# Kernel tuning notes

Hardware: AMD Instinct MI355X
Metric: run time of the kernel (lower is better)

The kernel has to match this reference:

```python
import math
import jax, jax.numpy as jnp
from jax import lax

D_MODEL = 1024
BATCH = 32
SEQ = 256
DEPTH = 4
DEC_BATCH = 8
DEC_SEQ = 4096
PAST_LEN = 256

GRID_W = 64
HEAD_DIM = 64
GQA_HEADS = 8
GQA_KV_HEADS = 2
GQA_GROUP = GQA_HEADS // GQA_KV_HEADS
GQA_WIDTH = GQA_HEADS * HEAD_DIM
CONV_WIDTH = D_MODEL // 4
DIFF_HEADS = 4
DIFF_QK_DIM = 32
DIFF_V_DIM = 2 * DIFF_QK_DIM
DIFF_WIDTH = DIFF_HEADS * DIFF_V_DIM
MIX_WIDTH = GQA_WIDTH + CONV_WIDTH + DIFF_WIDTH
IN_SIZES = (GQA_WIDTH, GQA_KV_HEADS * HEAD_DIM, GQA_KV_HEADS * HEAD_DIM,
            CONV_WIDTH, CONV_WIDTH, CONV_WIDTH,
            DIFF_HEADS * 2 * DIFF_QK_DIM, DIFF_HEADS * 2 * DIFF_QK_DIM, DIFF_WIDTH)
IN_WIDTH = sum(IN_SIZES)
D_FF = 2816
CONV_W = 3
Q_BLOCK = 128
ROPE_THETA = 10000.0
NORM_EPS = 1e-6
N_MOD = 6


def rms_norm(x, g):
    xf = x.astype(jnp.float32)
    y = xf * lax.rsqrt(jnp.mean(xf * xf, axis=-1, keepdims=True) + NORM_EPS)
    return (y * g.astype(jnp.float32)).astype(x.dtype)


def split_cols(z, sizes):
    out, s = [], 0
    for n in sizes:
        out.append(z[..., s:s + n])
        s += n
    return out


def dwconv3(x, w, b):
    t = x.shape[1]
    xp = jnp.pad(x, ((0, 0), (1, 1), (0, 0)))
    return xp[:, :t] * w[0] + xp[:, 1:t + 1] * w[1] + xp[:, 2:] * w[2] + b


def axial_rope_tables(n_rows, dim):
    row = jnp.repeat(jnp.arange(n_rows), GRID_W).astype(jnp.float32)
    col = jnp.tile(jnp.arange(GRID_W), n_rows).astype(jnp.float32)
    nf = dim // 4
    freqs = ROPE_THETA ** (-jnp.arange(nf, dtype=jnp.float32) / nf)
    ar = row[:, None] * freqs[None, :]
    ac = col[:, None] * freqs[None, :]
    ang = jnp.concatenate([ar, ar, ac, ac], axis=-1)
    return jnp.cos(ang), jnp.sin(ang)


def apply_rope(x, cos, sin):
    d = x.shape[-1]
    xr = x.reshape(*x.shape[:-1], 2, 2, d // 4)
    rot = jnp.stack([-xr[..., 1, :], xr[..., 0, :]], axis=-2).reshape(x.shape)
    bshape = (1, x.shape[1]) + (1,) * (x.ndim - 3) + (d,)
    return (x * cos.reshape(bshape) + rot * sin.reshape(bshape)).astype(x.dtype)


def over_query_blocks(fn, q):
    b, t = q.shape[:2]
    nb = t // Q_BLOCK
    qb = jnp.moveaxis(q.reshape(b, nb, Q_BLOCK, *q.shape[2:]), 1, 0)
    out = lax.map(fn, qb)
    return jnp.moveaxis(out, 0, 1).reshape(b, t, *out.shape[3:])


def gqa_attend(q, k, v):
    b, t = q.shape[:2]
    q5 = q.reshape(b, t, GQA_KV_HEADS, GQA_GROUP, HEAD_DIM)
    scale = HEAD_DIM ** -0.5

    def blk(qb):
        s = jnp.einsum('bqkgd,bskd->bkgqs', qb, k).astype(jnp.float32) * scale
        p = jax.nn.softmax(s, axis=-1).astype(v.dtype)
        return jnp.einsum('bkgqs,bskd->bqkgd', p, v)

    return over_query_blocks(blk, q5).reshape(b, t, GQA_WIDTH)


def diff_attend(q, k, v, lam):
    scale = DIFF_QK_DIM ** -0.5

    def blk(qb):
        s = jnp.einsum('bqhcd,bshcd->bhcqs', qb, k).astype(jnp.float32) * scale
        p = jax.nn.softmax(s, axis=-1)
        a = (p[:, :, 0] - lam * p[:, :, 1]).astype(v.dtype)
        return jnp.einsum('bhqs,bshd->bqhd', a, v)

    return over_query_blocks(blk, q)


def trunk_layer(x, cond, lam_init, rope, ctx, w_mod, b_mod, norm1_g, w_in, gqa_qn_g, gqa_kn_g,
                conv_w, conv_b, diff_qn_g, diff_kn_g, diff_lambda, diff_subln_g, w_out,
                norm2_g, ffn_up, ffn_conv_w, ffn_conv_b, ffn_down):
    b, t = x.shape[:2]
    mods = (jax.nn.silu(cond) @ w_mod + b_mod).reshape(cond.shape[0], 1, N_MOD, D_MODEL)
    sh1, sc1, g1, sh2, sc2, g2 = [mods[:, :, i] for i in range(N_MOD)]

    h = rms_norm(x, norm1_g) * (1 + sc1) + sh1
    z = h @ w_in
    qg, kg, vg, cb, cc, cu, qd, kd, vd = split_cols(z, IN_SIZES)
    qg = rms_norm(qg.reshape(b, t, GQA_HEADS, HEAD_DIM), gqa_qn_g)
    kg = rms_norm(kg.reshape(b, t, GQA_KV_HEADS, HEAD_DIM), gqa_kn_g)
    vg = vg.reshape(b, t, GQA_KV_HEADS, HEAD_DIM)
    qd = rms_norm(qd.reshape(b, t, DIFF_HEADS, 2, DIFF_QK_DIM), diff_qn_g)
    kd = rms_norm(kd.reshape(b, t, DIFF_HEADS, 2, DIFF_QK_DIM), diff_kn_g)
    vd = vd.reshape(b, t, DIFF_HEADS, DIFF_V_DIM)
    own = (kg, vg, kd, vd)

    if rope is None:
        kg_all, vg_all, kd_all, vd_all = kg, vg, kd, vd
    else:
        cos64, sin64, cos32, sin32 = rope
        qg = apply_rope(qg, cos64, sin64)
        qd = apply_rope(qd, cos32, sin32)
        ck_g, cv_g, ck_d, cv_d = ctx
        kg_all = jnp.concatenate([apply_rope(kg, cos64, sin64), ck_g.astype(kg.dtype)], axis=1)
        vg_all = jnp.concatenate([vg, cv_g.astype(vg.dtype)], axis=1)
        kd_all = jnp.concatenate([apply_rope(kd, cos32, sin32), ck_d.astype(kd.dtype)], axis=1)
        vd_all = jnp.concatenate([vd, cv_d.astype(vd.dtype)], axis=1)

    o_g = gqa_attend(qg, kg_all, vg_all)
    o_c = cb * dwconv3(cc * cu, conv_w, conv_b)
    lf = diff_lambda.astype(jnp.float32)
    lam = jnp.exp(jnp.sum(lf[0] * lf[1])) - jnp.exp(jnp.sum(lf[2] * lf[3])) + lam_init
    o_d = diff_attend(qd, kd_all, vd_all, lam)
    o_d = (rms_norm(o_d, diff_subln_g) * (1.0 - lam_init)).reshape(b, t, DIFF_WIDTH)
    x = x + g1 * (jnp.concatenate([o_g, o_c, o_d], axis=-1) @ w_out)

    h = rms_norm(x, norm2_g) * (1 + sc2) + sh2
    a, u = jnp.split(h @ ffn_up, 2, axis=-1)
    f = jax.nn.silu(dwconv3(a, ffn_conv_w, ffn_conv_b)) * u
    x = x + g2 * (f @ ffn_down)
    return x, own


def setup_inputs(seed: int = 0) -> dict:
    key = jax.random.key(seed)
    ks = jax.random.split(key, 32)
    f32 = jnp.float32
    nrm = lambda k, shape, s: jax.random.normal(k, shape, f32) * s
    return {
        'x_prompt': nrm(ks[0], (BATCH, SEQ, D_MODEL), 1.0),
        'x_sample': nrm(ks[1], (DEC_BATCH, DEC_SEQ, D_MODEL), 1.0),
        'cache_gqa_k': nrm(ks[2], (DEC_BATCH, DEPTH, PAST_LEN, GQA_KV_HEADS, HEAD_DIM), 1.0),
        'cache_gqa_v': nrm(ks[3], (DEC_BATCH, DEPTH, PAST_LEN, GQA_KV_HEADS, HEAD_DIM), 1.0),
        'cache_diff_k': nrm(ks[4], (DEC_BATCH, DEPTH, PAST_LEN, DIFF_HEADS, 2, DIFF_QK_DIM), 1.0),
        'cache_diff_v': nrm(ks[5], (DEC_BATCH, DEPTH, PAST_LEN, DIFF_HEADS, DIFF_V_DIM), 1.0),
        'c': nrm(ks[6], (DEC_BATCH, D_MODEL), 1.0),
        'c_ctx': nrm(ks[7], (D_MODEL,), 1.0),
        'w_mod': nrm(ks[8], (DEPTH, D_MODEL, N_MOD * D_MODEL), 0.5 * D_MODEL ** -0.5),
        'b_mod': nrm(ks[9], (DEPTH, N_MOD * D_MODEL), 0.01),
        'norm1_g': 1.0 + nrm(ks[10], (DEPTH, D_MODEL), 0.02),
        'w_in': nrm(ks[11], (DEPTH, D_MODEL, IN_WIDTH), D_MODEL ** -0.5),
        'gqa_qn_g': 1.0 + nrm(ks[12], (DEPTH, HEAD_DIM), 0.02),
        'gqa_kn_g': 1.0 + nrm(ks[13], (DEPTH, HEAD_DIM), 0.02),
        'conv_w': nrm(ks[14], (DEPTH, CONV_W, CONV_WIDTH), CONV_W ** -0.5),
        'conv_b': nrm(ks[15], (DEPTH, CONV_WIDTH), 0.01),
        'diff_qn_g': 1.0 + nrm(ks[16], (DEPTH, DIFF_QK_DIM), 0.02),
        'diff_kn_g': 1.0 + nrm(ks[17], (DEPTH, DIFF_QK_DIM), 0.02),
        'diff_lambda': nrm(ks[18], (DEPTH, 4, DIFF_QK_DIM), 0.1),
        'diff_subln_g': 1.0 + nrm(ks[19], (DEPTH, DIFF_V_DIM), 0.02),
        'w_out': nrm(ks[20], (DEPTH, MIX_WIDTH, D_MODEL), MIX_WIDTH ** -0.5),
        'norm2_g': 1.0 + nrm(ks[21], (DEPTH, D_MODEL), 0.02),
        'ffn_up': nrm(ks[22], (DEPTH, D_MODEL, 2 * D_FF), D_MODEL ** -0.5),
        'ffn_conv_w': nrm(ks[23], (DEPTH, CONV_W, D_FF), CONV_W ** -0.5),
        'ffn_conv_b': nrm(ks[24], (DEPTH, D_FF), 0.01),
        'ffn_down': nrm(ks[25], (DEPTH, D_FF, D_MODEL), D_FF ** -0.5),
    }


def reference(x_prompt, x_sample, cache_gqa_k, cache_gqa_v, cache_diff_k, cache_diff_v, c, c_ctx,
              w_mod, b_mod, norm1_g, w_in, gqa_qn_g, gqa_kn_g, conv_w, conv_b, diff_qn_g,
              diff_kn_g, diff_lambda, diff_subln_g, w_out, norm2_g, ffn_up, ffn_conv_w,
              ffn_conv_b, ffn_down):
    def layer_weights(l):
        return (w_mod[l], b_mod[l], norm1_g[l], w_in[l], gqa_qn_g[l], gqa_kn_g[l], conv_w[l],
                conv_b[l], diff_qn_g[l], diff_kn_g[l], diff_lambda[l], diff_subln_g[l], w_out[l],
                norm2_g[l], ffn_up[l], ffn_conv_w[l], ffn_conv_b[l], ffn_down[l])

    xp = x_prompt
    cond_ctx = c_ctx[None, :]
    ks_g, vs_g, ks_d, vs_d = [], [], [], []
    for l in range(DEPTH):
        lam_init = 0.8 - 0.6 * math.exp(-0.3 * l)
        xp, (kg, vg, kd, vd) = trunk_layer(xp, cond_ctx, lam_init, None, None, *layer_weights(l))
        ks_g.append(kg)
        vs_g.append(vg)
        ks_d.append(kd)
        vs_d.append(vd)
    new_gqa_k = jnp.stack(ks_g, axis=1)
    new_gqa_v = jnp.stack(vs_g, axis=1)
    new_diff_k = jnp.stack(ks_d, axis=1)
    new_diff_v = jnp.stack(vs_d, axis=1)

    n_rows = x_sample.shape[1] // GRID_W
    cos64, sin64 = axial_rope_tables(n_rows, HEAD_DIM)
    cos32, sin32 = axial_rope_tables(n_rows, DIFF_QK_DIM)
    rope = (cos64, sin64, cos32, sin32)
    xs = x_sample
    for l in range(DEPTH):
        lam_init = 0.8 - 0.6 * math.exp(-0.3 * l)
        ctx = (cache_gqa_k[:, l], cache_gqa_v[:, l], cache_diff_k[:, l], cache_diff_v[:, l])
        xs, _ = trunk_layer(xs, c, lam_init, rope, ctx, *layer_weights(l))

    return (xp, xs, new_gqa_k, new_gqa_v, new_diff_k, new_diff_v)
```

## Files before the change

### kernel.hip

```cpp
#include <hip/hip_runtime.h>
#include <hip/hip_cooperative_groups.h>
#include <cstdio>
#include <cstdint>
#include <cmath>
namespace cg = cooperative_groups;

#define LAS __attribute__((address_space(3)))
#define GAS __attribute__((address_space(1)))
typedef unsigned short bf16_t;
typedef short bf16x8 __attribute__((ext_vector_type(8)));
typedef short s16x4 __attribute__((ext_vector_type(4)));
typedef float f32x4 __attribute__((ext_vector_type(4)));
typedef float f32x16 __attribute__((ext_vector_type(16)));
typedef unsigned u32x4 __attribute__((ext_vector_type(4)));
typedef unsigned u32x2 __attribute__((ext_vector_type(2)));
typedef float f32x2 __attribute__((ext_vector_type(2)));
typedef __bf16 bf16x2_t __attribute__((ext_vector_type(2)));

__device__ __forceinline__ unsigned cvtpk(float lo, float hi) { f32x2 v = {lo, hi}; bf16x2_t b = __builtin_convertvector(v, bf16x2_t); return __builtin_bit_cast(unsigned, b); }
__device__ __forceinline__ int opaque_tid() { int t = threadIdx.x; asm volatile("" : "+v"(t)); return t; }
__device__ __forceinline__ float bf2f(unsigned short u) { return __uint_as_float(((unsigned)u) << 16); }

constexpr int DM = 1024, DEPTH = 4, NCOND = 9;
constexpr int M_CTX = 8192, M_ALL = 40960, NTM = 160;
// ... 7 lines not shown
constexpr size_t MiB = 1u << 20;
constexpr size_t WS_MODS = 1 * MiB;
constexpr size_t WS_MISC = 2 * MiB;
constexpr size_t WS_EDGE = 3 * MiB;
constexpr size_t EDGE_ELEMS = (size_t)NTM * 2 * DFF;
constexpr size_t WS_WIN = 16 * MiB;
constexpr size_t WS_WOUT = 34 * MiB;
constexpr size_t WS_WUP = 42 * MiB;
constexpr size_t WS_WDN = 86 * MiB;
constexpr size_t WS_XN = 108 * MiB;
constexpr size_t WS_U = 188 * MiB;
constexpr size_t WS_QG = WS_U, WS_QD = WS_QG + (size_t)M_ALL * 512 * 2, WS_KG = WS_QD + (size_t)M_ALL * 256 * 2;
constexpr size_t KROWS = 8192 + 8 * SLAT;
constexpr size_t WS_VG = WS_KG + KROWS * 128 * 2, WS_KD = WS_VG + KROWS * 128 * 2, WS_VD = WS_KD + KROWS * 256 * 2;
constexpr size_t WS_CB = WS_VD + KROWS * 256 * 2, WS_PB = WS_CB + (size_t)M_ALL * 256 * 2, WS_UEND = WS_PB + (size_t)M_ALL * 256 * 2;
constexpr size_t WS_END = WS_U + (size_t)M_ALL * DFF * 2;
static_assert(WS_UEND <= WS_END, "union");
constexpr int MI_LAM = 0, MI_R64C = 64, MI_R64S = MI_R64C + 1024, MI_R32C = MI_R64S + 1024, MI_R32S = MI_R32C + 512;

constexpr int RING_BYTES = 131072, XCH_OFF = RING_BYTES, MISC_OFF = RING_BYTES + 4096, LDS_BYTES = RING_BYTES + 4096 + 256;
constexpr size_t WS_CTL = 0, CTL_ZERO_BYTES = 65536;

struct TileInfo {
    int lat, seq, t0, ci, S; long R;
    __device__ __forceinline__ TileInfo(int pm) {
        if (pm < 32) { lat = 0; seq = pm; t0 = 0; ci = 0; S = 256; R = 256L * pm; }
        else { const int b = (pm - 32) >> 4; lat = 1; seq = b; t0 = ((pm - 32) & 15) * 256; ci = 1 + b; S = SLAT; R = 8192L + (long)SLAT * b; }
    }
};

namespace pg8 {
constexpr int BM = 256, BK = 64, HALF = 128, HTB = HALF * BK * 2, NXCD = 8, WGM = 8;
// ... 492 lines not shown
}

constexpr int NSLOT=3, SLOTB=8192;
constexpr int LDS_K=0, LDS_V=NSLOT*SLOTB, LDS_WS=2*NSLOT*SLOTB, LDS_OST=LDS_WS+NW*64*4, LDS_BYTES=LDS_OST+NW*4096;
constexpr float C2=0.125f*1.4426950408889634f;
__device__ __forceinline__ void glds16(const void*gsrc,unsigned lds_dst){unsigned keep;
  asm volatile("s_mov_b32 %0, m0\n\ts_mov_b32 m0, %2\n\ts_nop 0\n\tglobal_load_lds_dwordx4 %1, off\n\ts_mov_b32 m0, %0":"=&s"(keep):"v"(gsrc),"s"(lds_dst):"memory");}
__device__ __forceinline__ float max3f(float a,float b,float c){float r;asm("v_max3_f32 %0, %1, %2, %3":"=v"(r):"v"(a),"v"(b),"v"(c));return r;}
__device__ __forceinline__ float max2f(float a,float b){float r;asm("v_max_f32_e32 %0, %1, %2":"=v"(r):"v"(a),"v"(b));return r;}
__device__ __forceinline__ float fadd_s(float a,float b){float r;asm("v_add_f32_e32 %0, %1, %2":"=v"(r):"v"(a),"v"(b));return r;}
__device__ __forceinline__ float fsub_s(float a,float b){float r;asm("v_sub_f32_e32 %0, %1, %2":"=v"(r):"v"(a),"v"(b));return r;}
typedef float f32x2_t __attribute__((ext_vector_type(2))); typedef __bf16 bf16x2_t __attribute__((ext_vector_type(2)));
__device__ __forceinline__ unsigned cvtpk_s(float lo,float hi){f32x2_t v={lo,hi};bf16x2_t b=__builtin_convertvector(v,bf16x2_t);return __builtin_bit_cast(unsigned,b);}
#define WAIT_BAR(N) asm volatile("s_waitcnt vmcnt(" #N ") lgkmcnt(0)\n\ts_barrier":::"memory")

__device__ __forceinline__ void qkt(f32x16&p0,f32x16&p1,const char*Kslot,const bf16x8*qr,const f32x16&negm,int r32,int hi){
  const char*kb=Kslot+hi*1024+r32*16;
  #pragma unroll
  for(int d0=0;d0<4;++d0){
    const bf16x8 b0=*reinterpret_cast<const bf16x8*>(kb+d0*2048);
    const bf16x8 b1=*reinterpret_cast<const bf16x8*>(kb+d0*2048+512);
    if(d0==0){p0=__builtin_amdgcn_mfma_f32_32x32x16_bf16(b0,qr[0],negm,0,0,0);p1=__builtin_amdgcn_mfma_f32_32x32x16_bf16(b1,qr[0],negm,0,0,0);}
    else{p0=__builtin_amdgcn_mfma_f32_32x32x16_bf16(b0,qr[d0],p0,0,0,0);p1=__builtin_amdgcn_mfma_f32_32x32x16_bf16(b1,qr[d0],p1,0,0,0);}}
}
typedef __attribute__((address_space(3))) const char* lds_cptr;
typedef short v4i16_t __attribute__((ext_vector_type(4)));
__device__ __forceinline__ void kload8(bf16x8*kf,lds_cptr kp){
  kf[0]=*(const __attribute__((address_space(3))) bf16x8*)(kp);      kf[1]=*(const __attribute__((address_space(3))) bf16x8*)(kp+512);
  kf[2]=*(const __attribute__((address_space(3))) bf16x8*)(kp+2048); kf[3]=*(const __attribute__((address_space(3))) bf16x8*)(kp+2560);
  kf[4]=*(const __attribute__((address_space(3))) bf16x8*)(kp+4096); kf[5]=*(const __attribute__((address_space(3))) bf16x8*)(kp+4608);
  kf[6]=*(const __attribute__((address_space(3))) bf16x8*)(kp+6144); kf[7]=*(const __attribute__((address_space(3))) bf16x8*)(kp+6656);
}
__device__ __forceinline__ void kload2(bf16x8*kf,lds_cptr kp,int j){ kf[2*j]=*(const __attribute__((address_space(3))) bf16x8*)(kp+j*2048); kf[2*j+1]=*(const __attribute__((address_space(3))) bf16x8*)(kp+j*2048+512); }
__device__ __forceinline__ s16x4 vtr(lds_cptr p){ return __builtin_bit_cast(s16x4,__builtin_amdgcn_ds_read_tr16_b64_v4i16((__attribute__((address_space(3))) v4i16_t*)p)); }
// ... 13 lines not shown
      asm volatile("ds_read_b64_tr_b16 %0,%1 offset:%c2":"=&v"(lo[ks]):"v"(vb),"i"(d0*4096+ks*1024):"memory");
      asm volatile("ds_read_b64_tr_b16 %0,%1 offset:%c2":"=&v"(hi[ks]):"v"(vb),"i"(d0*4096+ks*1024+512):"memory");}
    asm volatile("s_waitcnt lgkmcnt(0)":::"memory");SBAR();
    #define PK(k) (bf16x8){lo[k][0],lo[k][1],lo[k][2],lo[k][3],hi[k][0],hi[k][1],hi[k][2],hi[k][3]}
    o[d0]=__builtin_amdgcn_mfma_f32_32x32x16_bf16(pa0,PK(0),o[d0],0,0,0);
    o[d0]=__builtin_amdgcn_mfma_f32_32x32x16_bf16(pa1,PK(1),o[d0],0,0,0);
    o[d0]=__builtin_amdgcn_mfma_f32_32x32x16_bf16(pa2,PK(2),o[d0],0,0,0);
    o[d0]=__builtin_amdgcn_mfma_f32_32x32x16_bf16(pa3,PK(3),o[d0],0,0,0);
    #undef PK
  }
}

#ifndef ATTN_STORE16
#define ATTN_STORE16(p,v) (*(GAS u32x4*)(p)=(v))
#endif
template<int THRL> __device__ __forceinline__ void attn_unit(const bf16*Qw0,int qp,const bf16*__restrict__ Kh,const bf16*__restrict__ Vh,int kvp,int NT,bf16*Ow0,int op,char*shm){
  const int tid=opaque_tid(),lane=tid&63,r32=lane&31,hi=lane>>5; const int wid=__builtin_amdgcn_readfirstlane(tid>>6);
  const bf16*Qw=Qw0+(long)(wid*QBLK)*qp;
  const unsigned lds0=(unsigned)(uintptr_t)shm;
  float*wsf=(float*)(shm+LDS_WS)+wid*64;
  const bf16*ksrc=Kh+(long)lane*kvp+wid*8;
  const bf16*vsrc=Vh+(long)(16*(wid&3)+(lane>>2))*kvp+(wid>>2)*32+(lane&3)*8;
  const unsigned kdst=lds0+LDS_K+wid*1024, vdst=lds0+LDS_V+wid*1024;
  #define DMA_K(t,slot) glds16(ksrc+(long)(t)*KVBLK*kvp,(unsigned)__builtin_amdgcn_readfirstlane(kdst+(slot)))
  #define DMA_V(t,slot) glds16(vsrc+(long)(t)*KVBLK*kvp,(unsigned)__builtin_amdgcn_readfirstlane(vdst+(slot)))
  const int vb0=(int)(lds0+LDS_V)+((lane>>4)&1)*32+(lane&3)*8+(4*hi+((lane&15)>>2))*64;
  const char*Kbase=shm+LDS_K; bf16x8 kf[8];
  const lds_cptr shm3=(lds_cptr)shm; const lds_cptr kp0=shm3+LDS_K+hi*1024+r32*16; const lds_cptr vp0=shm3+LDS_V+((lane>>4)&1)*32+(lane&3)*8+(4*hi+((lane&15)>>2))*64;
  DMA_K(0,0);DMA_V(0,0);DMA_K(1,SLOTB);
  bf16x8 qr[4];
  #pragma unroll
  for(int d0=0;d0<4;++d0)qr[d0]=*(const GAS bf16x8*)(&Qw[(long)r32*qp+d0*16+hi*8]);
  float mhat=0.f,l_reg=0.f;f32x16 o[2];o[0]=f32x16{};o[1]=f32x16{};f32x16 negm=f32x16{};asm volatile("":"+v"(negm));
  #define CMASK(P0,P1,t) do{}while(0)
  bool resc=false;
  #define START(P0,P1) do{ const float rm=rowmax(P0,P1); resc=false; \
    { const float dl=rm; mhat=fadd_s(mhat,dl); \
      _Pragma("unroll") for(int r=0;r<16;++r){P0[r]=fsub_s(P0[r],dl);P1[r]=fsub_s(P1[r],dl);} \
      _Pragma("unroll") for(int r=0;r<16;++r)negm[r]=-mhat; asm volatile("":"+v"(negm)); } \
    _Pragma("unroll") for(int r=0;r<16;++r)P0[r]=__builtin_amdgcn_exp2f(P0[r]); }while(0)
  #define RESC() do{ if(resc){ asm volatile("s_waitcnt lgkmcnt(0)":::"memory"); \
      _Pragma("unroll") for(int d_=0;d_<2;++d_) _Pragma("unroll") for(int r=0;r<16;++r)o[d_][r]*=wsf[crow(r,hi)]; } }while(0)
  f32x16 pA0,pA1,pB0,pB1;
  int sl_prev=0,sl_cur=0,sl_next=SLOTB;
  #define ROT() do{sl_prev=sl_cur;sl_cur=sl_next;sl_next=(sl_next==(NSLOT-1)*SLOTB)?0:sl_next+SLOTB;}while(0)
  DMA_K(2,2*SLOTB);
  WAIT_BAR(3);
  qkt(pA0,pA1,Kbase,qr,negm,r32,hi);asm volatile("s_nop 15\n\ts_nop 7":"+v"(pA0),"+v"(pA1));CMASK(pA0,pA1,0);
  START(pA0,pA1);
  _Pragma("unroll") for(int r=0;r<16;++r)pA1[r]=__builtin_amdgcn_exp2f(pA1[r]);
  WAIT_BAR(0);
  DMA_K(3,0);DMA_V(1,SLOTB);
  ROT();
  kload8(kf,kp0+sl_cur);
  WAIT_BAR(2);
  s16x4 vlo[8],vhi[8]; u32x4 pw0,pw1,pw2,pw3;
  #define PKW(P,B) cvtpk_s(P[B],P[B+1])
  #define PAF(k) __builtin_bit_cast(bf16x8,pw##k)
  #define VFR(i) (bf16x8){vlo[i][0],vlo[i][1],vlo[i][2],vlo[i][3],vhi[i][0],vhi[i][1],vhi[i][2],vhi[i][3]}
  #define PIN(x) asm volatile("":"+v"(x))
  #define MX3(a,b,c) __builtin_fmaxf(__builtin_fmaxf((a),(b)),(c))
  #define GAPA(MF,A0,A1,A2,A3,W0,W1,PW) do{ MF; sacc+=A0; sacc+=A1; sacc+=A2; sacc+=A3; PIN(sacc); W0; W1; PIN(PW); SBAR(); }while(0)
  #define EX(v) __builtin_amdgcn_exp2f(v)
  #define GAPB(MF,X,B) do{ MF; X[B]=EX(X[B]); X[B+1]=EX(X[B+1]); X[B+2]=EX(X[B+2]); X[B+3]=EX(X[B+3]); PIN(X); SBAR(); }while(0)
  #define VRD(i) do{ vlo[i]=vtr(vp_+(((i)>>2)*4096+((i)&3)*1024)); vhi[i]=vtr(vp_+(((i)>>2)*4096+((i)&3)*1024+512)); }while(0)
  #define KRD(G,j) do{ if(G){ kload2(kf,kp0+sl_next,j); SBAR(); } }while(0)
  #define STEP(C0,C1,P0,P1,t,GK,GV,GL) do{ SBAR(); \
    const lds_cptr vp_=vp0+sl_prev; \
    VRD(0); SBAR(); float sacc=(P0[0]+P0[1]); \
    GAPA(C0=__builtin_amdgcn_mfma_f32_32x32x16_bf16(kf[0],qr[0],negm,0,0,0), P0[2],P0[3],P0[4],P0[5],     pw0[0]=PKW(P0,0), pw0[1]=PKW(P0,2), pw0); \
    VRD(4); SBAR(); GAPA(C1=__builtin_amdgcn_mfma_f32_32x32x16_bf16(kf[1],qr[0],negm,0,0,0), P0[6],P0[7],P0[8],P0[9],     pw0[2]=PKW(P0,4), pw0[3]=PKW(P0,6), pw0); \
    VRD(1); SBAR(); GAPA(C0=__builtin_amdgcn_mfma_f32_32x32x16_bf16(kf[2],qr[1],C0,0,0,0),   P0[10],P0[11],P0[12],P0[13], pw1[0]=PKW(P0,8), pw1[1]=PKW(P0,10), pw1); \
    VRD(5); SBAR(); GAPA(C1=__builtin_amdgcn_mfma_f32_32x32x16_bf16(kf[3],qr[1],C1,0,0,0),   P0[14],P0[15],P1[0],P1[1],   pw1[2]=PKW(P0,12),pw1[3]=PKW(P0,14), pw1); \
    VRD(2); SBAR(); GAPA(C0=__builtin_amdgcn_mfma_f32_32x32x16_bf16(kf[4],qr[2],C0,0,0,0),   P1[2],P1[3],P1[4],P1[5],     pw2[0]=PKW(P1,0), pw2[1]=PKW(P1,2), pw2); \
    VRD(6); SBAR(); GAPA(C1=__builtin_amdgcn_mfma_f32_32x32x16_bf16(kf[5],qr[2],C1,0,0,0),   P1[6],P1[7],P1[8],P1[9],     pw2[2]=PKW(P1,4), pw2[3]=PKW(P1,6), pw2); \
    VRD(3); SBAR(); GAPA(C0=__builtin_amdgcn_mfma_f32_32x32x16_bf16(kf[6],qr[3],C0,0,0,0),   P1[10],P1[11],P1[12],P1[13], pw3[0]=PKW(P1,8), pw3[1]=PKW(P1,10), pw3); \
    VRD(7); SBAR(); GAPA(C1=__builtin_amdgcn_mfma_f32_32x32x16_bf16(kf[7],qr[3],C1,0,0,0),   P1[14],P1[15],0.f,0.f,       pw3[2]=PKW(P1,12),pw3[3]=PKW(P1,14), pw3); \
    l_reg+=sacc; \
    if(GK){DMA_K((t)+3,sl_cur);} if(GV){DMA_V((t)+1,sl_next);} \
    CMASK(C0,C1,t); \
    { float a=MX3(C0[0],C0[1],C1[0]),b=MX3(C0[2],C0[3],C1[1]); a=MX3(a,C1[2],C1[3]); \
      _Pragma("unroll") for(int r=4;r<16;r+=4){a=MX3(a,C0[r],C0[r+1]);b=MX3(b,C0[r+2],C0[r+3]);a=MX3(a,C1[r],C1[r+1]);b=MX3(b,C1[r+2],C1[r+3]);} \
      float rm=__builtin_fmaxf(a,b); { auto rr=__builtin_amdgcn_permlane32_swap(__float_as_uint(rm),__float_as_uint(rm),false,false); rm=__builtin_fmaxf(__uint_as_float(rr[0]),__uint_as_float(rr[1])); } \
      resc=false; \
      if(__builtin_expect(__any(rm>(float)THRL),0)){ const float dl=__builtin_fmaxf(rm,0.f); mhat+=dl; \
        _Pragma("unroll") for(int r=0;r<16;++r){C0[r]-=dl;C1[r]-=dl;} \
        _Pragma("unroll") for(int r=0;r<16;++r)negm[r]=-mhat; asm volatile("":"+v"(negm)); \
        const float f=__builtin_amdgcn_exp2f(-dl); l_reg*=f; if(hi==0)wsf[r32]=f; resc=true; } } \
    SBAR(); \
    GAPB(o[0]=__builtin_amdgcn_mfma_f32_32x32x16_bf16(PAF(0),VFR(0),o[0],0,0,0), C0,0); \
    GAPB(o[1]=__builtin_amdgcn_mfma_f32_32x32x16_bf16(PAF(0),VFR(4),o[1],0,0,0), C0,4); \
    KRD(GL,0); GAPB(o[0]=__builtin_amdgcn_mfma_f32_32x32x16_bf16(PAF(1),VFR(1),o[0],0,0,0), C0,8); \
    KRD(GL,1); GAPB(o[1]=__builtin_amdgcn_mfma_f32_32x32x16_bf16(PAF(1),VFR(5),o[1],0,0,0), C0,12); \
    KRD(GL,2); GAPB(o[0]=__builtin_amdgcn_mfma_f32_32x32x16_bf16(PAF(2),VFR(2),o[0],0,0,0), C1,0); \
    KRD(GL,3); GAPB(o[1]=__builtin_amdgcn_mfma_f32_32x32x16_bf16(PAF(2),VFR(6),o[1],0,0,0), C1,4); \
    GAPB(o[0]=__builtin_amdgcn_mfma_f32_32x32x16_bf16(PAF(3),VFR(3),o[0],0,0,0), C1,8); \
    GAPB(o[1]=__builtin_amdgcn_mfma_f32_32x32x16_bf16(PAF(3),VFR(7),o[1],0,0,0), C1,12); \
    }while(0)
  int t=1;
  #undef CMASK
  #define CMASK(P0,P1,t) do{}while(0)
  for(;t+5<NT;t+=2){
    STEP(pB0,pB1,pA0,pA1,t,true,true,true);     WAIT_BAR(2); RESC(); ROT();
    STEP(pA0,pA1,pB0,pB1,t+1,true,true,true);   WAIT_BAR(2); RESC(); ROT();
  }
  #undef CMASK
  #define CMASK(P0,P1,t) do{}while(0)
  #define ENDW(tt) do{ if((tt)+3<NT){WAIT_BAR(2);} else if((tt)+2<NT){WAIT_BAR(1);} else {WAIT_BAR(0);} }while(0)
  for(;t+1<NT;t+=2){
    STEP(pB0,pB1,pA0,pA1,t,(t+3<NT),(t+1<NT),(t+1<NT));       ENDW(t);   RESC(); ROT();
// ... 8 lines not shown
  #undef VFR
  #undef PIN
  #undef MX3
  #undef GAPA
  #undef GAPB
  #undef EX
  #undef VRD
  #undef KRD
  #undef STEP
  #undef ENDW
  {auto rr=__builtin_amdgcn_permlane32_swap(__float_as_uint(l_reg),__float_as_uint(l_reg),false,false);l_reg=__uint_as_float(rr[0])+__uint_as_float(rr[1]);}
  if(hi==0)wsf[32+r32]=l_reg;asm volatile("s_waitcnt lgkmcnt(0)":::"memory");
  float rli[16];
  #pragma unroll
  for(int r=0;r<16;++r)rli[r]=__builtin_amdgcn_rcpf(wsf[32+crow(r,hi)]);
  bf16*Ow=Ow0+(long)(wid*QBLK)*op;
  { bf16*stg=(bf16*)(shm+LDS_OST)+wid*2048;
    #pragma unroll
    for(int r=0;r<16;++r){const int orow=crow(r,hi);
      #pragma unroll
      for(int d0=0;d0<2;++d0)stg[orow*64+d0*32+r32]=__float2bfloat16(o[d0][r]*rli[r]);}
    asm volatile("s_waitcnt lgkmcnt(0)":::"memory");
    #pragma unroll
    for(int i=0;i<4;++i){const int row=i*8+(lane>>3),ch=lane&7; const u32x4 v=*(const u32x4*)(stg+row*64+ch*8); ATTN_STORE16(Ow+(long)row*op+ch*8,v);} }
  asm volatile("s_waitcnt lgkmcnt(0)\n\ts_barrier":::"memory");
  #undef DMA_K
  #undef DMA_V
  #undef CMASK
  #undef START
  #undef RESC
  #undef ROT
}
#undef SBAR
#undef WAIT_BAR
}

struct AttnArgs { const bf16_t *QG, *QD, *KG, *VG, *KD, *VD, *CB, *PB; bf16_t* MIX; const float* conv_w; const float* conv_b; const float* subln_g; float lam, lam_init; };

__device__ __forceinline__ void attn_gqa_unit(const AttnArgs& A, LAS char* lds, char* lds_generic, int lat, int seq, int qh, int qb) {
    const long R = lat ? 8192L + (long)SLAT * seq : 256L * seq; const int S = lat ? SLAT : 256;
    const size_t grow0 = (lat ? 8192 + (size_t)4096 * seq : (size_t)256 * seq) + 256 * qb;
    const int kvh = qh >> 2;
    int NT = S / 64; asm volatile("" : "+s"(NT));
    typedef attn64::bf16 abf;
    attn64::attn_unit<8>((const abf*)(A.QG + grow0 * 512 + 64 * qh), 512, (const abf*)(A.KG + (R * 2 + (long)kvh * S) * 64), (const abf*)(A.VG + (R * 2 + (long)kvh * S) * 64), 64, NT,
                         (abf*)(A.MIX + grow0 * 1024 + 64 * qh), 1024, lds_generic);
}
__device__ __forceinline__ void attn_diff_unit(const AttnArgs& A, LAS char* lds, int lat, int seq, int hd, int qb) {
    const int tid_ = opaque_tid(); const int wave = __builtin_amdgcn_readfirstlane(tid_ >> 6), lane = tid_ & 63, r32 = lane & 31, h = lane >> 5;
    const long R = lat ? 8192L + (long)SLAT * seq : 256L * seq; const int S = lat ? SLAT : 256;
    const size_t grow0 = (lat ? 8192 + (size_t)4096 * seq : (size_t)256 * seq) + 256 * qb + 32 * wave;
    f32x16 o0[2], o1[2]; float l0, l1;
    const bf16_t* V = A.VD + (R * 4 + (long)hd * S) * 64;
    int NT = S / 64; asm volatile("" : "+s"(NT)); const int tst = (int)((((blockIdx.x >> 3) & 31) * NT) >> 5);
    if (wave < 4) { flash_pass<32, false>(A.QD + grow0 * 256 + 64 * hd, 256, A.KD + (R * 8 + (long)(hd * 2) * S) * 32, V, NT, tst, lds, o0, l0);
        flash_pass<32, false>(A.QD + grow0 * 256 + 64 * hd + 32, 256, A.KD + (R * 8 + (long)(hd * 2 + 1) * S) * 32, V, NT, tst, lds, o1, l1); }
    else { flash_pass<32, true>(A.QD + grow0 * 256 + 64 * hd, 256, A.KD + (R * 8 + (long)(hd * 2) * S) * 32, V, NT, tst, lds, o0, l0);
        flash_pass<32, true>(A.QD + grow0 * 256 + 64 * hd + 32, 256, A.KD + (R * 8 + (long)(hd * 2 + 1) * S) * 32, V, NT, tst, lds, o1, l1); }
    const float i0 = 1.f / l0, i1 = A.lam / l1;
    float ss = 0.f;
#pragma unroll
    for (int db = 0; db < 2; ++db)
#pragma unroll
        for (int r = 0; r < 16; ++r) { const float v = o0[db][r] * i0 - o1[db][r] * i1; o0[db][r] = v; ss += v * v; }
    ss = xhalf_sum(ss);
    const float rstd = rsqrtf(ss * (1.f / 64.f) + EPS) * (1.f - A.lam_init);
#pragma unroll
    for (int db = 0; db < 2; ++db)
#pragma unroll
        for (int g = 0; g < 4; ++g) { const f32x4 g4 = *(const GAS f32x4*)(A.subln_g + 32 * db + 8 * g + 4 * h);
#pragma unroll
            for (int e = 0; e < 4; ++e) o0[db][4 * g + e] *= rstd * g4[e]; }
    store_ot(o0, A.MIX + (grow0 + r32) * 1024 + 768 + 64 * hd, h);
}

__device__ __forceinline__ void attn_phase(const AttnArgs& A, LAS char* lds, char* lds_generic, int G) {
    for (int u = blockIdx.x; u < 1920; u += G) {
        if (u < 512) { const int b = u & 7, r = u >> 3; attn_diff_unit(A, lds, 1, b, r >> 4, r & 15); }
        else if (u < 1536) { const int v = u - 512, b = v & 7, r = v >> 3; attn_gqa_unit(A, lds, lds_generic, 1, b, r & 7, r >> 3); }
        else if (u < 1664) { const int w = u - 1536; attn_diff_unit(A, lds, 0, w >> 2, w & 3, 0); }
        else { const int w = u - 1664; attn_gqa_unit(A, lds, lds_generic, 0, w >> 3, w & 7, 0); }
    }
    const int tid_c = opaque_tid();
    for (int idx = blockIdx.x * 512 + tid_c; idx < M_ALL * 32; idx += G * 512) {
        const int row = idx >> 5, c8 = (idx & 31) * 8;
        int t, S; if (row < M_CTX) { t = row & 255; S = 256; } else { t = (row - M_CTX) & 4095; S = 4096; }
        const u32x4 z = {0, 0, 0, 0};
        const u32x4 pc = *(const GAS u32x4*)(A.PB + (size_t)row * 256 + c8);
        const u32x4 pp = t > 0 ? *(const GAS u32x4*)(A.PB + (size_t)(row - 1) * 256 + c8) : z;
        const u32x4 pn = t < S - 1 ? *(const GAS u32x4*)(A.PB + (size_t)(row + 1) * 256 + c8) : z;
        const u32x4 cb = *(const GAS u32x4*)(A.CB + (size_t)row * 256 + c8);
        float res[8];
#pragma unroll
        for (int j = 0; j < 8; ++j) {
            const int sh = (j & 1) * 16;
// ... 241 lines not shown
            norm_phase(xin_ctx, xin_lat, P.norm1_g + l * DM, (const float*)(ws + WS_MODS) + (size_t)l * NCOND * 6144, 0, (bf16_t*)(ws + WS_XN), G);
            cache_phase(P, l, G);
        PHASE_END
        PHASE_BEGIN {
            const float* MISC = (const float*)(ws + WS_MISC);
            pg8::Gemm g{(const bf16_t*)(ws + WS_XN), (const bf16_t*)(ws + WS_WIN) + (size_t)l * INW * 1024, M_ALL, INW, 1024}; pg8::StaticOrder S; S.init(M_ALL, INW, G, blockIdx.x);
            EpiIn E{l, P.gqa_qn_g + l * 64, P.gqa_kn_g + l * 64, P.diff_qn_g + l * 32, P.diff_kn_g + l * 32, MISC + MI_R64C, MISC + MI_R64S, MISC + MI_R32C, MISC + MI_R32S,
                    (bf16_t*)(ws + WS_QG), (bf16_t*)(ws + WS_QD), (bf16_t*)(ws + WS_KG), (bf16_t*)(ws + WS_VG), (bf16_t*)(ws + WS_KD), (bf16_t*)(ws + WS_VD), (bf16_t*)(ws + WS_CB), (bf16_t*)(ws + WS_PB), outp};
#ifndef SKIP_IN
            pg8::gemm_phase(lds, lds + XCH_OFF, g, S, E);
#endif
        } PHASE_END
        PHASE_BEGIN {
            const float* MISC = (const float*)(ws + WS_MISC);
            AttnArgs A{(const bf16_t*)(ws + WS_QG), (const bf16_t*)(ws + WS_QD), (const bf16_t*)(ws + WS_KG), (const bf16_t*)(ws + WS_VG), (const bf16_t*)(ws + WS_KD), (const bf16_t*)(ws + WS_VD),
                       (const bf16_t*)(ws + WS_CB), (const bf16_t*)(ws + WS_PB), (bf16_t*)(ws + WS_XN), P.conv_w + l * 768, P.conv_b + l * 256, P.diff_subln_g + l * 64, MISC[MI_LAM + l], P.lam_init[l]};
#ifndef SKIP_ATT
            attn_phase(A, (LAS char*)lds, (char*)lds_raw, G);
#endif
        } PHASE_END
        PHASE_BEGIN {
            const float* xin_ctx = l == 0 ? P.x_prompt : outp; const float* xin_lat = l == 0 ? P.x_sample : outp + (size_t)M_CTX * DM;
            pg8::Gemm g{(const bf16_t*)(ws + WS_XN), (const bf16_t*)(ws + WS_WOUT) + (size_t)l * 1024 * 1024, M_ALL, 1024, 1024}; pg8::StaticOrder S; S.init(M_ALL, 1024, G, blockIdx.x);
            EpiRes E{xin_ctx, xin_lat, outp, (const float*)(ws + WS_MODS) + (size_t)l * NCOND * 6144 + 2 * 1024};
#ifndef SKIP_RES
            pg8::gemm_phase(lds, lds + XCH_OFF, g, S, E);
#endif
        } PHASE_END
        PHASE_BEGIN
            norm_phase(outp, outp + (size_t)M_CTX * DM, P.norm2_g + l * DM, (const float*)(ws + WS_MODS) + (size_t)l * NCOND * 6144, 3, (bf16_t*)(ws + WS_XN), G);
        PHASE_END
// ... 56 lines not shown
```

Measured before the change: 7.797 ms.

## Route differential attention through the pipelined attn64 kernel with 32-dim QK

Differential attention previously used a separate flash_pass path. It now reuses the hand-scheduled attn64 attn_unit, templated on QK dimension (32) and output mode, and runs the two softmax passes as two full-block units. The first pass output is spilled to a global scratch buffer, then combined with the second pass for the lambda subtraction and the sub-layer RMSNorm before a staged store. The aim is to give the diff heads the same DMA-pipelined, MFMA-interleaved schedule as GQA. The cost is the global scratch round trip and 32-lane shuffle reductions for the row norms.

```diff
diff --git a/kernel.hip b/kernel.hip
--- a/kernel.hip
+++ b/kernel.hip
@@ -45,8 +45,9 @@
 constexpr size_t KROWS = 8192 + 8 * SLAT;
 constexpr size_t WS_VG = WS_KG + KROWS * 128 * 2, WS_KD = WS_VG + KROWS * 128 * 2, WS_VD = WS_KD + KROWS * 256 * 2;
 constexpr size_t WS_CB = WS_VD + KROWS * 256 * 2, WS_PB = WS_CB + (size_t)M_ALL * 256 * 2, WS_UEND = WS_PB + (size_t)M_ALL * 256 * 2;
-constexpr size_t WS_END = WS_U + (size_t)M_ALL * DFF * 2;
-static_assert(WS_UEND <= WS_END, "union");
+constexpr size_t WS_DSCR = WS_U + (size_t)M_ALL * DFF * 2;
+constexpr size_t WS_END = WS_DSCR + 32 * MiB;
+static_assert(WS_UEND <= WS_DSCR, "union");
 constexpr int MI_LAM = 0, MI_R64C = 64, MI_R64S = MI_R64C + 1024, MI_R32C = MI_R64S + 1024, MI_R32S = MI_R32C + 512;
 
 constexpr int RING_BYTES = 131072, XCH_OFF = RING_BYTES, MISC_OFF = RING_BYTES + 4096, LDS_BYTES = RING_BYTES + 4096 + 256;
@@ -569,10 +570,10 @@
 __device__ __forceinline__ unsigned cvtpk_s(float lo,float hi){f32x2_t v={lo,hi};bf16x2_t b=__builtin_convertvector(v,bf16x2_t);return __builtin_bit_cast(unsigned,b);}
 #define WAIT_BAR(N) asm volatile("s_waitcnt vmcnt(" #N ") lgkmcnt(0)\n\ts_barrier":::"memory")
 
-__device__ __forceinline__ void qkt(f32x16&p0,f32x16&p1,const char*Kslot,const bf16x8*qr,const f32x16&negm,int r32,int hi){
+template<int NDS_> __device__ __forceinline__ void qkt(f32x16&p0,f32x16&p1,const char*Kslot,const bf16x8*qr,const f32x16&negm,int r32,int hi){
   const char*kb=Kslot+hi*1024+r32*16;
   #pragma unroll
-  for(int d0=0;d0<4;++d0){
+  for(int d0=0;d0<NDS_;++d0){
     const bf16x8 b0=*reinterpret_cast<const bf16x8*>(kb+d0*2048);
     const bf16x8 b1=*reinterpret_cast<const bf16x8*>(kb+d0*2048+512);
     if(d0==0){p0=__builtin_amdgcn_mfma_f32_32x32x16_bf16(b0,qr[0],negm,0,0,0);p1=__builtin_amdgcn_mfma_f32_32x32x16_bf16(b1,qr[0],negm,0,0,0);}
@@ -616,23 +617,35 @@
 #ifndef ATTN_STORE16
 #define ATTN_STORE16(p,v) (*(GAS u32x4*)(p)=(v))
 #endif
-template<int THRL> __device__ __forceinline__ void attn_unit(const bf16*Qw0,int qp,const bf16*__restrict__ Kh,const bf16*__restrict__ Vh,int kvp,int NT,bf16*Ow0,int op,char*shm){
+__device__ __forceinline__ void stage_store(const f32x16 (&o)[2],bf16*Ow,int op,char*shm,int wid,int lane,int r32,int hi){
+  bf16*stg=(bf16*)(shm+LDS_OST)+wid*2048;
+  #pragma unroll
+  for(int r=0;r<16;++r){const int orow=crow(r,hi);
+    #pragma unroll
+    for(int d0=0;d0<2;++d0)stg[orow*64+d0*32+r32]=__float2bfloat16(o[d0][r]);}
+  asm volatile("s_waitcnt lgkmcnt(0)":::"memory");
+  #pragma unroll
+  for(int i=0;i<4;++i){const int row=i*8+(lane>>3),ch=lane&7; const u32x4 v=*(const u32x4*)(stg+row*64+ch*8); ATTN_STORE16(Ow+(long)row*op+ch*8,v);}
+}
+template<int THRL,int MODE,int DQ> __device__ __forceinline__ void attn_unit(const bf16*Qw0,int qp,const bf16*__restrict__ Kh,int kp,const bf16*__restrict__ Vh,int vp,int NT,bf16*Ow0,int op,char*shm,f32x16 (&oret)[2]){
+  constexpr int NDS=DQ/16;
   const int tid=opaque_tid(),lane=tid&63,r32=lane&31,hi=lane>>5; const int wid=__builtin_amdgcn_readfirstlane(tid>>6);
   const bf16*Qw=Qw0+(long)(wid*QBLK)*qp;
   const unsigned lds0=(unsigned)(uintptr_t)shm;
   float*wsf=(float*)(shm+LDS_WS)+wid*64;
-  const bf16*ksrc=Kh+(long)lane*kvp+wid*8;
-  const bf16*vsrc=Vh+(long)(16*(wid&3)+(lane>>2))*kvp+(wid>>2)*32+(lane&3)*8;
-  const unsigned kdst=lds0+LDS_K+wid*1024, vdst=lds0+LDS_V+wid*1024;
-  #define DMA_K(t,slot) glds16(ksrc+(long)(t)*KVBLK*kvp,(unsigned)__builtin_amdgcn_readfirstlane(kdst+(slot)))
-  #define DMA_V(t,slot) glds16(vsrc+(long)(t)*KVBLK*kvp,(unsigned)__builtin_amdgcn_readfirstlane(vdst+(slot)))
+  const int kch=(DQ==64)?wid:(wid&3);
+  const bf16*ksrc=Kh+(long)lane*kp+kch*8;
+  const bf16*vsrc=Vh+(long)(16*(wid&3)+(lane>>2))*vp+(wid>>2)*32+(lane&3)*8;
+  const unsigned kdst=lds0+LDS_K+kch*1024, vdst=lds0+LDS_V+wid*1024;
+  #define DMA_K(t,slot) glds16(ksrc+(long)(t)*KVBLK*kp,(unsigned)__builtin_amdgcn_readfirstlane(kdst+(slot)))
+  #define DMA_V(t,slot) glds16(vsrc+(long)(t)*KVBLK*vp,(unsigned)__builtin_amdgcn_readfirstlane(vdst+(slot)))
   const int vb0=(int)(lds0+LDS_V)+((lane>>4)&1)*32+(lane&3)*8+(4*hi+((lane&15)>>2))*64;
   const char*Kbase=shm+LDS_K; bf16x8 kf[8];
   const lds_cptr shm3=(lds_cptr)shm; const lds_cptr kp0=shm3+LDS_K+hi*1024+r32*16; const lds_cptr vp0=shm3+LDS_V+((lane>>4)&1)*32+(lane&3)*8+(4*hi+((lane&15)>>2))*64;
   DMA_K(0,0);DMA_V(0,0);DMA_K(1,SLOTB);
   bf16x8 qr[4];
   #pragma unroll
-  for(int d0=0;d0<4;++d0)qr[d0]=*(const GAS bf16x8*)(&Qw[(long)r32*qp+d0*16+hi*8]);
+  for(int d0=0;d0<NDS;++d0)qr[d0]=*(const GAS bf16x8*)(&Qw[(long)r32*qp+d0*16+hi*8]);
   float mhat=0.f,l_reg=0.f;f32x16 o[2];o[0]=f32x16{};o[1]=f32x16{};f32x16 negm=f32x16{};asm volatile("":"+v"(negm));
   #define CMASK(P0,P1,t) do{}while(0)
   bool resc=false;
@@ -648,13 +661,13 @@
   #define ROT() do{sl_prev=sl_cur;sl_cur=sl_next;sl_next=(sl_next==(NSLOT-1)*SLOTB)?0:sl_next+SLOTB;}while(0)
   DMA_K(2,2*SLOTB);
   WAIT_BAR(3);
-  qkt(pA0,pA1,Kbase,qr,negm,r32,hi);asm volatile("s_nop 15\n\ts_nop 7":"+v"(pA0),"+v"(pA1));CMASK(pA0,pA1,0);
+  qkt<NDS>(pA0,pA1,Kbase,qr,negm,r32,hi);asm volatile("s_nop 15\n\ts_nop 7":"+v"(pA0),"+v"(pA1));CMASK(pA0,pA1,0);
   START(pA0,pA1);
   _Pragma("unroll") for(int r=0;r<16;++r)pA1[r]=__builtin_amdgcn_exp2f(pA1[r]);
   WAIT_BAR(0);
   DMA_K(3,0);DMA_V(1,SLOTB);
   ROT();
-  kload8(kf,kp0+sl_cur);
+  if constexpr(DQ==64) kload8(kf,kp0+sl_cur); else { kload2(kf,kp0+sl_cur,0); kload2(kf,kp0+sl_cur,1); }
   WAIT_BAR(2);
   s16x4 vlo[8],vhi[8]; u32x4 pw0,pw1,pw2,pw3;
   #define PKW(P,B) cvtpk_s(P[B],P[B+1])
@@ -674,10 +687,10 @@
     VRD(4); SBAR(); GAPA(C1=__builtin_amdgcn_mfma_f32_32x32x16_bf16(kf[1],qr[0],negm,0,0,0), P0[6],P0[7],P0[8],P0[9],     pw0[2]=PKW(P0,4), pw0[3]=PKW(P0,6), pw0); \
     VRD(1); SBAR(); GAPA(C0=__builtin_amdgcn_mfma_f32_32x32x16_bf16(kf[2],qr[1],C0,0,0,0),   P0[10],P0[11],P0[12],P0[13], pw1[0]=PKW(P0,8), pw1[1]=PKW(P0,10), pw1); \
     VRD(5); SBAR(); GAPA(C1=__builtin_amdgcn_mfma_f32_32x32x16_bf16(kf[3],qr[1],C1,0,0,0),   P0[14],P0[15],P1[0],P1[1],   pw1[2]=PKW(P0,12),pw1[3]=PKW(P0,14), pw1); \
-    VRD(2); SBAR(); GAPA(C0=__builtin_amdgcn_mfma_f32_32x32x16_bf16(kf[4],qr[2],C0,0,0,0),   P1[2],P1[3],P1[4],P1[5],     pw2[0]=PKW(P1,0), pw2[1]=PKW(P1,2), pw2); \
-    VRD(6); SBAR(); GAPA(C1=__builtin_amdgcn_mfma_f32_32x32x16_bf16(kf[5],qr[2],C1,0,0,0),   P1[6],P1[7],P1[8],P1[9],     pw2[2]=PKW(P1,4), pw2[3]=PKW(P1,6), pw2); \
-    VRD(3); SBAR(); GAPA(C0=__builtin_amdgcn_mfma_f32_32x32x16_bf16(kf[6],qr[3],C0,0,0,0),   P1[10],P1[11],P1[12],P1[13], pw3[0]=PKW(P1,8), pw3[1]=PKW(P1,10), pw3); \
-    VRD(7); SBAR(); GAPA(C1=__builtin_amdgcn_mfma_f32_32x32x16_bf16(kf[7],qr[3],C1,0,0,0),   P1[14],P1[15],0.f,0.f,       pw3[2]=PKW(P1,12),pw3[3]=PKW(P1,14), pw3); \
+    VRD(2); SBAR(); GAPA(if constexpr(DQ==64) C0=__builtin_amdgcn_mfma_f32_32x32x16_bf16(kf[4],qr[2],C0,0,0,0),   P1[2],P1[3],P1[4],P1[5],     pw2[0]=PKW(P1,0), pw2[1]=PKW(P1,2), pw2); \
+    VRD(6); SBAR(); GAPA(if constexpr(DQ==64) C1=__builtin_amdgcn_mfma_f32_32x32x16_bf16(kf[5],qr[2],C1,0,0,0),   P1[6],P1[7],P1[8],P1[9],     pw2[2]=PKW(P1,4), pw2[3]=PKW(P1,6), pw2); \
+    VRD(3); SBAR(); GAPA(if constexpr(DQ==64) C0=__builtin_amdgcn_mfma_f32_32x32x16_bf16(kf[6],qr[3],C0,0,0,0),   P1[10],P1[11],P1[12],P1[13], pw3[0]=PKW(P1,8), pw3[1]=PKW(P1,10), pw3); \
+    VRD(7); SBAR(); GAPA(if constexpr(DQ==64) C1=__builtin_amdgcn_mfma_f32_32x32x16_bf16(kf[7],qr[3],C1,0,0,0),   P1[14],P1[15],0.f,0.f,       pw3[2]=PKW(P1,12),pw3[3]=PKW(P1,14), pw3); \
     l_reg+=sacc; \
     if(GK){DMA_K((t)+3,sl_cur);} if(GV){DMA_V((t)+1,sl_next);} \
     CMASK(C0,C1,t); \
@@ -694,8 +707,8 @@
     GAPB(o[1]=__builtin_amdgcn_mfma_f32_32x32x16_bf16(PAF(0),VFR(4),o[1],0,0,0), C0,4); \
     KRD(GL,0); GAPB(o[0]=__builtin_amdgcn_mfma_f32_32x32x16_bf16(PAF(1),VFR(1),o[0],0,0,0), C0,8); \
     KRD(GL,1); GAPB(o[1]=__builtin_amdgcn_mfma_f32_32x32x16_bf16(PAF(1),VFR(5),o[1],0,0,0), C0,12); \
-    KRD(GL,2); GAPB(o[0]=__builtin_amdgcn_mfma_f32_32x32x16_bf16(PAF(2),VFR(2),o[0],0,0,0), C1,0); \
-    KRD(GL,3); GAPB(o[1]=__builtin_amdgcn_mfma_f32_32x32x16_bf16(PAF(2),VFR(6),o[1],0,0,0), C1,4); \
+    if constexpr(DQ==64) KRD(GL,2); GAPB(o[0]=__builtin_amdgcn_mfma_f32_32x32x16_bf16(PAF(2),VFR(2),o[0],0,0,0), C1,0); \
+    if constexpr(DQ==64) KRD(GL,3); GAPB(o[1]=__builtin_amdgcn_mfma_f32_32x32x16_bf16(PAF(2),VFR(6),o[1],0,0,0), C1,4); \
     GAPB(o[0]=__builtin_amdgcn_mfma_f32_32x32x16_bf16(PAF(3),VFR(3),o[0],0,0,0), C1,8); \
     GAPB(o[1]=__builtin_amdgcn_mfma_f32_32x32x16_bf16(PAF(3),VFR(7),o[1],0,0,0), C1,12); \
     }while(0)
@@ -734,15 +747,10 @@
   float rli[16];
   #pragma unroll
   for(int r=0;r<16;++r)rli[r]=__builtin_amdgcn_rcpf(wsf[32+crow(r,hi)]);
-  bf16*Ow=Ow0+(long)(wid*QBLK)*op;
-  { bf16*stg=(bf16*)(shm+LDS_OST)+wid*2048;
-    #pragma unroll
-    for(int r=0;r<16;++r){const int orow=crow(r,hi);
-      #pragma unroll
-      for(int d0=0;d0<2;++d0)stg[orow*64+d0*32+r32]=__float2bfloat16(o[d0][r]*rli[r]);}
-    asm volatile("s_waitcnt lgkmcnt(0)":::"memory");
-    #pragma unroll
-    for(int i=0;i<4;++i){const int row=i*8+(lane>>3),ch=lane&7; const u32x4 v=*(const u32x4*)(stg+row*64+ch*8); ATTN_STORE16(Ow+(long)row*op+ch*8,v);} }
+  #pragma unroll
+  for(int r=0;r<16;++r){o[0][r]*=rli[r];o[1][r]*=rli[r];}
+  if constexpr(MODE==0){ bf16*Ow=Ow0+(long)(wid*QBLK)*op; stage_store(o,Ow,op,shm,wid,lane,r32,hi); }
+  else { oret[0]=o[0]; oret[1]=o[1]; }
   asm volatile("s_waitcnt lgkmcnt(0)\n\ts_barrier":::"memory");
   #undef DMA_K
   #undef DMA_V
@@ -755,7 +763,7 @@
 #undef WAIT_BAR
 }
 
-struct AttnArgs { const bf16_t *QG, *QD, *KG, *VG, *KD, *VD, *CB, *PB; bf16_t* MIX; const float* conv_w; const float* conv_b; const float* subln_g; float lam, lam_init; };
+struct AttnArgs { const bf16_t *QG, *QD, *KG, *VG, *KD, *VD, *CB, *PB; bf16_t* MIX; const float* conv_w; const float* conv_b; const float* subln_g; float lam, lam_init; float* dscr; };
 
 __device__ __forceinline__ void attn_gqa_unit(const AttnArgs& A, LAS char* lds, char* lds_generic, int lat, int seq, int qh, int qb) {
     const long R = lat ? 8192L + (long)SLAT * seq : 256L * seq; const int S = lat ? SLAT : 256;
@@ -763,42 +771,46 @@
     const int kvh = qh >> 2;
     int NT = S / 64; asm volatile("" : "+s"(NT));
     typedef attn64::bf16 abf;
-    attn64::attn_unit<8>((const abf*)(A.QG + grow0 * 512 + 64 * qh), 512, (const abf*)(A.KG + (R * 2 + (long)kvh * S) * 64), (const abf*)(A.VG + (R * 2 + (long)kvh * S) * 64), 64, NT,
-                         (abf*)(A.MIX + grow0 * 1024 + 64 * qh), 1024, lds_generic);
-}
-__device__ __forceinline__ void attn_diff_unit(const AttnArgs& A, LAS char* lds, int lat, int seq, int hd, int qb) {
+    f32x16 dummy[2];
+    attn64::attn_unit<8, 0, 64>((const abf*)(A.QG + grow0 * 512 + 64 * qh), 512, (const abf*)(A.KG + (R * 2 + (long)kvh * S) * 64), 64, (const abf*)(A.VG + (R * 2 + (long)kvh * S) * 64), 64, NT,
+                                (abf*)(A.MIX + grow0 * 1024 + 64 * qh), 1024, lds_generic, dummy);
+}
+__device__ __forceinline__ void attn_diff_unit(const AttnArgs& A, LAS char* lds, char* lds_generic, int lat, int seq, int hd, int qb) {
     const int tid_ = opaque_tid(); const int wave = __builtin_amdgcn_readfirstlane(tid_ >> 6), lane = tid_ & 63, r32 = lane & 31, h = lane >> 5;
     const long R = lat ? 8192L + (long)SLAT * seq : 256L * seq; const int S = lat ? SLAT : 256;
-    const size_t grow0 = (lat ? 8192 + (size_t)4096 * seq : (size_t)256 * seq) + 256 * qb + 32 * wave;
-    f32x16 o0[2], o1[2]; float l0, l1;
-    const bf16_t* V = A.VD + (R * 4 + (long)hd * S) * 64;
-    int NT = S / 64; asm volatile("" : "+s"(NT)); const int tst = (int)((((blockIdx.x >> 3) & 31) * NT) >> 5);
-    if (wave < 4) { flash_pass<32, false>(A.QD + grow0 * 256 + 64 * hd, 256, A.KD + (R * 8 + (long)(hd * 2) * S) * 32, V, NT, tst, lds, o0, l0);
-        flash_pass<32, false>(A.QD + grow0 * 256 + 64 * hd + 32, 256, A.KD + (R * 8 + (long)(hd * 2 + 1) * S) * 32, V, NT, tst, lds, o1, l1); }
-    else { flash_pass<32, true>(A.QD + grow0 * 256 + 64 * hd, 256, A.KD + (R * 8 + (long)(hd * 2) * S) * 32, V, NT, tst, lds, o0, l0);
-        flash_pass<32, true>(A.QD + grow0 * 256 + 64 * hd + 32, 256, A.KD + (R * 8 + (long)(hd * 2 + 1) * S) * 32, V, NT, tst, lds, o1, l1); }
-    const float i0 = 1.f / l0, i1 = A.lam / l1;
-    float ss = 0.f;
-#pragma unroll
-    for (int db = 0; db < 2; ++db)
-#pragma unroll
-        for (int r = 0; r < 16; ++r) { const float v = o0[db][r] * i0 - o1[db][r] * i1; o0[db][r] = v; ss += v * v; }
-    ss = xhalf_sum(ss);
-    const float rstd = rsqrtf(ss * (1.f / 64.f) + EPS) * (1.f - A.lam_init);
-#pragma unroll
-    for (int db = 0; db < 2; ++db)
-#pragma unroll
-        for (int g = 0; g < 4; ++g) { const f32x4 g4 = *(const GAS f32x4*)(A.subln_g + 32 * db + 8 * g + 4 * h);
-#pragma unroll
-            for (int e = 0; e < 4; ++e) o0[db][4 * g + e] *= rstd * g4[e]; }
-    store_ot(o0, A.MIX + (grow0 + r32) * 1024 + 768 + 64 * hd, h);
+    const size_t grow0 = (lat ? 8192 + (size_t)4096 * seq : (size_t)256 * seq) + 256 * qb;
+    int NT = S / 64; asm volatile("" : "+s"(NT));
+    typedef attn64::bf16 abf;
+    const abf* V = (const abf*)(A.VD + (R * 4 + (long)hd * S) * 64);
+    f32x16 oa[2], ob[2];
+    attn64::attn_unit<8, 1, 32>((const abf*)(A.QD + grow0 * 256 + 64 * hd), 256, (const abf*)(A.KD + (R * 8 + (long)(hd * 2) * S) * 32), 32, V, 64, NT, (abf*)nullptr, 0, lds_generic, oa);
+    GAS float* scr = (GAS float*)A.dscr + ((size_t)(blockIdx.x * 8 + wave) * 32) * 64 + lane;
+#pragma unroll
+    for (int d0 = 0; d0 < 2; ++d0)
+#pragma unroll
+        for (int r = 0; r < 16; ++r) scr[(d0 * 16 + r) * 64] = oa[d0][r];
+    attn64::attn_unit<8, 1, 32>((const abf*)(A.QD + grow0 * 256 + 64 * hd + 32), 256, (const abf*)(A.KD + (R * 8 + (long)(hd * 2 + 1) * S) * 32), 32, V, 64, NT, (abf*)nullptr, 0, lds_generic, ob);
+    float ss[16];
+#pragma unroll
+    for (int r = 0; r < 16; ++r) {
+        const float v0 = scr[r * 64] - A.lam * ob[0][r], v1 = scr[(16 + r) * 64] - A.lam * ob[1][r];
+        ob[0][r] = v0; ob[1][r] = v1; ss[r] = v0 * v0 + v1 * v1;
+    }
+#pragma unroll
+    for (int o = 1; o < 32; o <<= 1)
+#pragma unroll
+        for (int r = 0; r < 16; ++r) ss[r] += __shfl_xor(ss[r], o);
+    const float g0 = A.subln_g[r32], g1 = A.subln_g[32 + r32], sc = 1.f - A.lam_init;
+#pragma unroll
+    for (int r = 0; r < 16; ++r) { const float rstd = rsqrtf(ss[r] * (1.f / 64.f) + EPS) * sc; ob[0][r] *= rstd * g0; ob[1][r] *= rstd * g1; }
+    attn64::stage_store(ob, (abf*)(A.MIX + (grow0 + 32 * wave) * 1024 + 768 + 64 * hd), 1024, lds_generic, wave, lane, r32, h);
 }
 
 __device__ __forceinline__ void attn_phase(const AttnArgs& A, LAS char* lds, char* lds_generic, int G) {
     for (int u = blockIdx.x; u < 1920; u += G) {
-        if (u < 512) { const int b = u & 7, r = u >> 3; attn_diff_unit(A, lds, 1, b, r >> 4, r & 15); }
+        if (u < 512) { const int b = u & 7, r = u >> 3; attn_diff_unit(A, lds, lds_generic, 1, b, r >> 4, r & 15); }
         else if (u < 1536) { const int v = u - 512, b = v & 7, r = v >> 3; attn_gqa_unit(A, lds, lds_generic, 1, b, r & 7, r >> 3); }
-        else if (u < 1664) { const int w = u - 1536; attn_diff_unit(A, lds, 0, w >> 2, w & 3, 0); }
+        else if (u < 1664) { const int w = u - 1536; attn_diff_unit(A, lds, lds_generic, 0, w >> 2, w & 3, 0); }
         else { const int w = u - 1664; attn_gqa_unit(A, lds, lds_generic, 0, w >> 3, w & 7, 0); }
     }
     const int tid_c = opaque_tid();
@@ -1070,7 +1082,7 @@
         PHASE_BEGIN {
             const float* MISC = (const float*)(ws + WS_MISC);
             AttnArgs A{(const bf16_t*)(ws + WS_QG), (const bf16_t*)(ws + WS_QD), (const bf16_t*)(ws + WS_KG), (const bf16_t*)(ws + WS_VG), (const bf16_t*)(ws + WS_KD), (const bf16_t*)(ws + WS_VD),
-                       (const bf16_t*)(ws + WS_CB), (const bf16_t*)(ws + WS_PB), (bf16_t*)(ws + WS_XN), P.conv_w + l * 768, P.conv_b + l * 256, P.diff_subln_g + l * 64, MISC[MI_LAM + l], P.lam_init[l]};
+                       (const bf16_t*)(ws + WS_CB), (const bf16_t*)(ws + WS_PB), (bf16_t*)(ws + WS_XN), P.conv_w + l * 768, P.conv_b + l * 256, P.diff_subln_g + l * 64, MISC[MI_LAM + l], P.lam_init[l], (float*)(ws + WS_DSCR)};
 #ifndef SKIP_ATT
             attn_phase(A, (LAS char*)lds, (char*)lds_raw, G);
 #endif
```

New measurement: 7.683 ms. Within noise of the previous version (-1.5%).
